# Performance work log

Measured on AMD Instinct MI355X. Metric: run time of the kernel, lower is better.

The kernel has to match this reference:

```python
"""Hybrid decoder trunk: DEPTH post-norm (DeepNorm) layers, each a macaron sandwich
  x <- LN(alpha*x + 0.5*SwiGLU_a(x))
  x <- LN(alpha*x + Mixer(x))
  x <- LN(alpha*x + 0.5*SwiGLU_b(x))
where Mixer is a Hymba-style set of parallel head groups reading the same normalised input:
  group A: forgetting attention (FoX) heads, cumulative log-forget-gate logit bias,
  group B: differential attention heads with ALiBi,
  group C: chunked causal spatial gating (gMLP SGU) heads,
all fed by ONE combined input projection and merged by concatenation into ONE output projection.
Input x: (BATCH, SEQ, D_MODEL) float32. Output: (BATCH, SEQ, D_MODEL).
Per-layer parameters are stacked along a leading DEPTH axis.
"""
import math
import jax, jax.numpy as jnp
from jax import lax

D_MODEL = 1024
BATCH = 8
SEQ = 4096
DEPTH = 2

HEAD_DIM = 64
FOX_HEADS = (3 * D_MODEL) // (8 * HEAD_DIM)
FOX_WIDTH = FOX_HEADS * HEAD_DIM
DIFF_QK_DIM = 32
DIFF_V_DIM = 2 * DIFF_QK_DIM
DIFF_HEADS = D_MODEL // (4 * DIFF_V_DIM)
DIFF_WIDTH = DIFF_HEADS * DIFF_V_DIM
SGU_HEAD_DIM = 64
SGU_WIDTH = D_MODEL - FOX_WIDTH - DIFF_WIDTH
SGU_HEADS = SGU_WIDTH // SGU_HEAD_DIM
CHUNK = 128
Q_BLOCK = 128
IN_COLS = 3 * FOX_WIDTH + FOX_HEADS + 3 * DIFF_WIDTH + 2 * SGU_WIDTH
D_FF = 2816
ALPHA = (2 * DEPTH) ** 0.25
BETA = (8 * DEPTH) ** -0.25
LN_EPS = 1e-5
NEG_INF = -1e30


def _layer_norm(x, g, b):
    xf = x.astype(jnp.float32)
    mu = jnp.mean(xf, axis=-1, keepdims=True)
    var = jnp.mean(jnp.square(xf - mu), axis=-1, keepdims=True)
    return ((xf - mu) * lax.rsqrt(var + LN_EPS)).astype(x.dtype) * g + b


def _swiglu(x, w_gate, w_up, w_down):
    return (jax.nn.silu(x @ w_gate) * (x @ w_up)) @ w_down


def _to_blocks(a):
    b, s = a.shape[0], a.shape[1]
    a = a.reshape((b, s // Q_BLOCK, Q_BLOCK) + a.shape[2:])
    return jnp.moveaxis(a, 1, 0)


def _from_blocks(a):
    a = jnp.moveaxis(a, 0, 1)
    return a.reshape((a.shape[0], a.shape[1] * a.shape[2]) + a.shape[3:])


def _forgetting_attention(q, k, v, log_f):
    seq = q.shape[1]
    scale = HEAD_DIM ** -0.5
    c = jnp.cumsum(log_f, axis=1)
    c_k = jnp.transpose(c, (0, 2, 1))
    k_pos = jnp.arange(seq)

    def block(args):
        q_blk, c_blk, i = args
        q_pos = i * Q_BLOCK + jnp.arange(Q_BLOCK)
        s = jnp.einsum('bqhd,bkhd->bhqk', q_blk, k, preferred_element_type=jnp.float32) * scale
        s = s + jnp.transpose(c_blk, (0, 2, 1))[..., None] - c_k[:, :, None, :]
        s = jnp.where(k_pos[None, :] <= q_pos[:, None], s, NEG_INF)
        p = jax.nn.softmax(s, axis=-1).astype(v.dtype)
        return jnp.einsum('bhqk,bkhd->bqhd', p, v)

    nb = seq // Q_BLOCK
    out = lax.map(block, (_to_blocks(q), _to_blocks(c), jnp.arange(nb)))
    return _from_blocks(out)


def _diff_attention(q, k, v, lam, lam_init, norm_g):
    seq = q.shape[1]
    scale = DIFF_QK_DIM ** -0.5
    slopes = 2.0 ** (-8.0 * jnp.arange(1, DIFF_HEADS + 1, dtype=jnp.float32) / DIFF_HEADS)
    k_pos = jnp.arange(seq)

    def block(args):
        q_blk, i = args
        q_pos = i * Q_BLOCK + jnp.arange(Q_BLOCK)
        dist = (q_pos[:, None] - k_pos[None, :]).astype(jnp.float32)
        s = jnp.einsum('bqhmd,bkhmd->bhmqk', q_blk, k, preferred_element_type=jnp.float32) * scale
        s = s - slopes[None, :, None, None, None] * dist[None, None, None]
        s = jnp.where(dist >= 0, s, NEG_INF)
        p = jax.nn.softmax(s, axis=-1)
        a = (p[:, :, 0] - lam * p[:, :, 1]).astype(v.dtype)
        return jnp.einsum('bhqk,bkhe->bqhe', a, v)

    nb = seq // Q_BLOCK
    o = _from_blocks(lax.map(block, (_to_blocks(q), jnp.arange(nb))))
    of = o.astype(jnp.float32)
    o = (of * lax.rsqrt(jnp.mean(jnp.square(of), axis=-1, keepdims=True) + LN_EPS)).astype(v.dtype)
    o = o * norm_g.reshape(DIFF_HEADS, DIFF_V_DIM)
    return o * (1.0 - lam_init)


def _chunked_spatial_gating(z, ln_g, ln_b, w_s, b_s):
    u, g = jnp.split(z, 2, axis=-1)
    g = _layer_norm(g, ln_g, ln_b)
    b, s, _ = g.shape
    g = g.reshape(b, s // CHUNK, CHUNK, SGU_HEADS, SGU_HEAD_DIM)
    w = jnp.tril(w_s)
    mixed = jnp.einsum('hts,bcshd->bcthd', w, g) + jnp.transpose(b_s)[None, None, :, :, None]
    return u * mixed.reshape(b, s, SGU_WIDTH)


def _hybrid_mixer(x, w_in, f_bias, lq1, lk1, lq2, lk2, lam_init, diff_norm_g,
                  sgu_ln_g, sgu_ln_b, sgu_w_s, sgu_b_s, w_out):
    b, s, _ = x.shape
    proj = x @ w_in
    i1 = 3 * FOX_WIDTH
    i2 = i1 + FOX_HEADS
    i3 = i2 + 3 * DIFF_WIDTH
    fox_qkv, fox_f, diff_qkv, sgu_z = jnp.split(proj, [i1, i2, i3], axis=-1)
    fq, fk, fv = [t.reshape(b, s, FOX_HEADS, HEAD_DIM) for t in jnp.split(fox_qkv, 3, axis=-1)]
    log_f = jax.nn.log_sigmoid(fox_f.astype(jnp.float32) + f_bias.astype(jnp.float32))
    y_fox = _forgetting_attention(fq, fk, fv, log_f).reshape(b, s, FOX_WIDTH)
    dq, dk, dv = jnp.split(diff_qkv, 3, axis=-1)
    dq = dq.reshape(b, s, DIFF_HEADS, 2, DIFF_QK_DIM)
    dk = dk.reshape(b, s, DIFF_HEADS, 2, DIFF_QK_DIM)
    dv = dv.reshape(b, s, DIFF_HEADS, DIFF_V_DIM)
    lam = (jnp.exp(jnp.sum(lq1.astype(jnp.float32) * lk1.astype(jnp.float32)))
           - jnp.exp(jnp.sum(lq2.astype(jnp.float32) * lk2.astype(jnp.float32))) + lam_init)
    y_diff = _diff_attention(dq, dk, dv, lam, lam_init, diff_norm_g).reshape(b, s, DIFF_WIDTH)
    y_sgu = _chunked_spatial_gating(jax.nn.gelu(sgu_z), sgu_ln_g, sgu_ln_b, sgu_w_s, sgu_b_s)
    return jnp.concatenate([y_fox, y_diff, y_sgu], axis=-1) @ w_out


def setup_inputs(seed: int = 0) -> dict:
    key = jax.random.key(seed)
    ks = jax.random.split(key, 32)
    L, D, F = DEPTH, D_MODEL, D_FF

    def nrm(k, shape, scale):
        return jax.random.normal(k, shape, jnp.float32) * scale

    def gain(k, shape):
        return 1.0 + nrm(k, shape, 0.02)

    return {
        'x': nrm(ks[0], (BATCH, SEQ, D), 1.0),
        'ffn_a_w_gate': nrm(ks[1], (L, D, F), D ** -0.5),
        'ffn_a_w_up': nrm(ks[2], (L, D, F), D ** -0.5),
        'ffn_a_w_down': nrm(ks[3], (L, F, D), BETA * F ** -0.5),
        'norm_a_g': gain(ks[4], (L, D)),
        'norm_a_b': nrm(ks[5], (L, D), 0.02),
        'w_in': nrm(ks[6], (L, D, IN_COLS), D ** -0.5),
        'fox_f_bias': jax.random.uniform(ks[7], (L, FOX_HEADS), jnp.float32, 1.0, 4.0),
        'diff_lambda_q1': nrm(ks[8], (L, DIFF_QK_DIM), 0.1),
        'diff_lambda_k1': nrm(ks[9], (L, DIFF_QK_DIM), 0.1),
        'diff_lambda_q2': nrm(ks[10], (L, DIFF_QK_DIM), 0.1),
        'diff_lambda_k2': nrm(ks[11], (L, DIFF_QK_DIM), 0.1),
        'diff_norm_g': gain(ks[12], (L, DIFF_WIDTH)),
        'sgu_norm_g': gain(ks[13], (L, SGU_WIDTH)),
        'sgu_norm_b': nrm(ks[14], (L, SGU_WIDTH), 0.02),
        'sgu_w_s': nrm(ks[15], (L, SGU_HEADS, CHUNK, CHUNK), CHUNK ** -0.5),
        'sgu_b_s': 1.0 + nrm(ks[16], (L, SGU_HEADS, CHUNK), 0.1),
        'w_out': nrm(ks[17], (L, D, D), BETA * D ** -0.5),
        'norm_m_g': gain(ks[18], (L, D)),
        'norm_m_b': nrm(ks[19], (L, D), 0.02),
        'ffn_b_w_gate': nrm(ks[20], (L, D, F), D ** -0.5),
        'ffn_b_w_up': nrm(ks[21], (L, D, F), D ** -0.5),
        'ffn_b_w_down': nrm(ks[22], (L, F, D), BETA * F ** -0.5),
        'norm_b_g': gain(ks[23], (L, D)),
        'norm_b_b': nrm(ks[24], (L, D), 0.02),
    }


def reference(x, ffn_a_w_gate, ffn_a_w_up, ffn_a_w_down, norm_a_g, norm_a_b,
              w_in, fox_f_bias, diff_lambda_q1, diff_lambda_k1, diff_lambda_q2, diff_lambda_k2,
              diff_norm_g, sgu_norm_g, sgu_norm_b, sgu_w_s, sgu_b_s, w_out, norm_m_g, norm_m_b,
              ffn_b_w_gate, ffn_b_w_up, ffn_b_w_down, norm_b_g, norm_b_b):
    h = x
    for l in range(DEPTH):
        lam_init = 0.8 - 0.6 * math.exp(-0.3 * l)
        h = _layer_norm(ALPHA * h + 0.5 * _swiglu(h, ffn_a_w_gate[l], ffn_a_w_up[l], ffn_a_w_down[l]),
                        norm_a_g[l], norm_a_b[l])
        m = _hybrid_mixer(h, w_in[l], fox_f_bias[l], diff_lambda_q1[l], diff_lambda_k1[l],
                          diff_lambda_q2[l], diff_lambda_k2[l], lam_init, diff_norm_g[l],
                          sgu_norm_g[l], sgu_norm_b[l], sgu_w_s[l], sgu_b_s[l], w_out[l])
        h = _layer_norm(ALPHA * h + m, norm_m_g[l], norm_m_b[l])
        h = _layer_norm(ALPHA * h + 0.5 * _swiglu(h, ffn_b_w_gate[l], ffn_b_w_up[l], ffn_b_w_down[l]),
                        norm_b_g[l], norm_b_b[l])
    return h
```

## Files before the change

kernel.hip:

```cpp
#include <hip/hip_runtime.h>
#include <hip/hip_cooperative_groups.h>
#include <cstdio>
#include <cstdint>
namespace cg = cooperative_groups;
namespace pg8 {
#define PG8_LAS __attribute__((address_space(3)))
typedef unsigned short bf16_t;
typedef short bf16x8 __attribute__((ext_vector_type(8)));
typedef float f32x4 __attribute__((ext_vector_type(4)));
typedef unsigned u32x4 __attribute__((ext_vector_type(4)));
constexpr int BM = 256, BK = 64, HALF = 128, HTB = HALF * BK * 2  , STAGE_BYTES = 8 * HTB, NXCD = 8, WGM = 8;

__host__ __device__ __forceinline__ int lds_byte(int r, int c) { const int st = (r >> 4) * 2 + (c >> 5), rr = r & 15, cc = c & 31, ob = rr * 64 + cc * 2; return st * 1024 + (ob ^ (((ob >> 9) & 1) << 5)); }
__host__ __device__ __forceinline__ void stage_rc(int b, int& R, int& C) { const int st = b / 1024, sb = b % 1024, swz = sb ^ (((sb >> 9) & 1) << 5); R = (st >> 1) * 16 + swz / 64; C = (st & 1) * 32 + (swz % 64) / 2; }
__host__ __device__ __forceinline__ int perm32(int rho) { const int n = rho >> 4, i = rho & 15; return 8 * (i >> 2) + 4 * n + (i & 3); }

struct Unit { int pm, pn; };
struct Gemm { const bf16_t* A; const bf16_t* Bt; int M, N, K; };

struct StaticOrder {
    int nM, nN, nwg, G, c;
    __host__ __device__ void init(int M, int N, int G_, int c_) { nM = M / BM; nN = N / BM; nwg = nM * nN; G = G_; c = c_; }
    __host__ __device__ bool next(int i, Unit& u) const {
        const long L = (long)i * G + c; if (L >= nwg) return false;
// ... 218 lines not shown
#pragma unroll
                        for (int m = 0; m < 4; ++m) {
                            const int row = row0 + ai * 128 + m * 16;
                            const f32x4 v0 = acc[ai][bj][m][0], v1 = acc[ai][bj][m][1];
#pragma unroll
                            for (int j = 0; j < 6; ++j) { const float xx = (j < 4 ? v0[j & 3] : v1[j & 3]) + fbias[j]; LF[(size_t)row * 8 + j] = (fminf(xx, 0.f) - log1pf(__expf(-fabsf(xx)))) * LOG2E; }
                        }
                }
            } else {
                const float sc = (blk < 3) ? 0.125f * LOG2E : ((blk == 9 || blk == 10) ? 0.17677669529663687f * LOG2E : 1.0f);
                const bool gel = (blk >= 15);
                const int col0 = blk * 128 + wc * 32 + 8 * fq;
#pragma unroll
                for (int ai = 0; ai < 2; ++ai)
#pragma unroll
                    for (int m = 0; m < 4; ++m) {
                        bf16_t* rowp = O + (size_t)(row0 + ai * 128 + m * 16) * NPROJ + col0;
                        f32x4 v0 = acc[ai][bj][m][0], v1 = acc[ai][bj][m][1];
                        if (gel) {
#pragma unroll
                            for (int j = 0; j < 4; ++j) { v0[j] = gelu_tanh_f(v0[j]); v1[j] = gelu_tanh_f(v1[j]); }
                        }
                        v0 = v0 * sc; v1 = v1 * sc;
                        u32x4 w; w.x = cvtpk(v0[0], v0[1]); w.y = cvtpk(v0[2], v0[3]); w.z = cvtpk(v1[0], v1[1]); w.w = cvtpk(v1[2], v1[3]);
                        *(u32x4*)rowp = w;
                    }
            }
        }
    }
};
struct EpiResid {
    static constexpr bool PERM = false, AFTER_DRAIN = false;
    const float* base; float* out; float ca, cb;
    __device__ __forceinline__ void operator()(const f32x4 (&acc)[2][2][4][2], const pg8::Unit& u, int wr, int wc, int fr, int fq) const {
        const int row0 = u.pm * 256 + wr * 64 + fr, col0 = u.pn * 256 + wc * 32 + 4 * fq;
#pragma unroll
        for (int ai = 0; ai < 2; ++ai)
#pragma unroll
            for (int m = 0; m < 4; ++m) {
                const size_t off = (size_t)(row0 + ai * 128 + m * 16) * DM + col0;
#pragma unroll
                for (int bj = 0; bj < 2; ++bj)
#pragma unroll
                    for (int n = 0; n < 2; ++n) {
                        const f32x4 bs = *(const f32x4*)(base + off + bj * 128 + n * 16);
                        *(f32x4*)(out + off + bj * 128 + n * 16) = bs * ca + acc[ai][bj][m][n] * cb;
                    }
            }
    }
};

__device__ __forceinline__ void p0_item(const float* W, int ldw, int K, int k0, int src0, int nvalid, bf16_t* WT, int drow0, LAS float* scr, int lane) {
    const int c32 = lane & 31; const bool ok = c32 < nvalid;
#pragma unroll 8
    for (int i = 0; i < 32; ++i) { const int kk = 2 * i + (lane >> 5); scr[kk * 33 + c32] = ok ? W[(size_t)(k0 + kk) * ldw + src0 + c32] : 0.f; }
    asm volatile("s_waitcnt lgkmcnt(0)" ::: "memory");
    const int c = lane & 7;
#pragma unroll
    for (int j = 0; j < 4; ++j) {
        const int n = (lane >> 3) + 8 * j; const LAS float* s = scr + (8 * c) * 33 + n;
        u32x4 o; o.x = cvtpk(s[0 * 33], s[1 * 33]); o.y = cvtpk(s[2 * 33], s[3 * 33]); o.z = cvtpk(s[4 * 33], s[5 * 33]); o.w = cvtpk(s[6 * 33], s[7 * 33]);
        *(u32x4*)(WT + (size_t)(drow0 + n) * K + k0 + 8 * c) = o;
    }
    asm volatile("s_waitcnt lgkmcnt(0)" ::: "memory");
}
__device__ __forceinline__ void prologue(PP p, LAS unsigned char* lds, int G) {
    int tid_ = threadIdx.x; asm volatile("" : "+v"(tid_)); const int tid = tid_, lane = tid & 63, wave = tid >> 6;
    LAS float* scr = (LAS float*)(lds + wave * 16384);
    const int gw = blockIdx.x * 8 + wave, NGW = G * 8;
    unsigned char* ws = p->ws;
    constexpr int I_G = 88 * 16, I_D = 44 * 32, I_IN = 88 * 16, I_OUT = 16 * 32;
    constexpr int PER_L = 6 * I_G + I_IN + I_OUT;
    static_assert(I_G == I_D, "items");
    for (int it = gw; it < DEPTH * PER_L; it += NGW) {
        const int l = it / PER_L; int r = it % PER_L;
        if (r < 6 * I_G) {
            const int w = r / I_G; r %= I_G; const int ab = w / 3, kind = w % 3;
            if (kind < 2) {
                const float* W = (ab == 0 ? (kind == 0 ? p->ffn_a_g : p->ffn_a_u) : (kind == 0 ? p->ffn_b_g : p->ffn_b_u)) + (size_t)l * DM * FF;
                bf16_t* WT = (bf16_t*)(ws + WS_WGU) + (size_t)(l * 2 + ab) * NGU * DM;
                const int kb = r / 88, nb = r % 88, n0 = 32 * nb;
                p0_item(W, FF, DM, 64 * kb, n0, 32, WT, (n0 / 128) * 256 + (n0 % 128) + kind * 128, scr, lane);
            } else {
                const float* W = (ab == 0 ? p->ffn_a_d : p->ffn_b_d) + (size_t)l * FF * DM;
                bf16_t* WT = (bf16_t*)(ws + WS_WD) + (size_t)(l * 2 + ab) * DM * FF;
                const int kb = r / 32, nb = r % 32;
                p0_item(W, DM, FF, 64 * kb, 32 * nb, 32, WT, 32 * nb, scr, lane);
            }
        } else if (r < 6 * I_G + I_IN) {
            r -= 6 * I_G;
            const float* W = p->w_in + (size_t)l * DM * IN_COLS; bf16_t* WT = (bf16_t*)(ws + WS_WIN) + (size_t)l * NPROJ * DM;
            const int kb = r / 88, db = r % 88, d0 = 32 * db;
            int src, nv;
            if (d0 < 1152) { src = d0; nv = 32; } else if (d0 < 2688) { src = d0 + 6; nv = 32; } else if (d0 == 2688) { src = 1152; nv = 6; } else { src = 0; nv = 0; }
            p0_item(W, IN_COLS, DM, 64 * kb, src, nv, WT, d0, scr, lane);
        } else {
            r -= 6 * I_G + I_IN;
            const float* W = p->w_out + (size_t)l * DM * DM; bf16_t* WT = (bf16_t*)(ws + WS_WOUT) + (size_t)l * DM * DM;
            const int kb = r / 32, nb = r % 32;
            p0_item(W, DM, DM, 64 * kb, 32 * nb, 32, WT, 32 * nb, scr, lane);
        }
    }
    {
        const size_t n4 = (size_t)T * DM / 4; bf16_t* hb = (bf16_t*)(ws + WS_HB);
        for (size_t i = (size_t)blockIdx.x * 512 + tid; i < n4; i += (size_t)G * 512) {
            const f32x4 v = ((const f32x4*)p->x)[i]; u32x2 o; o.x = cvtpk(v[0], v[1]); o.y = cvtpk(v[2], v[3]); ((u32x2*)hb)[i] = o;
        }
    }
    {
        bf16_t* wsg = (bf16_t*)(ws + WS_WSG); const int n = DEPTH * 6 * 128 * 128;
        for (int i = blockIdx.x * 512 + tid; i < n; i += G * 512) { const int s = i & 127, t = (i >> 7) & 127; const float v = (s <= t) ? p->sgu_w[i] : 0.f; wsg[i] = (bf16_t)(cvtpk(v, 0.f) & 0xffffu); }
    }
    if (blockIdx.x == 0 && tid < 64) {
        unsigned* ctl = (unsigned*)(ws + WS_CTL);
        if (tid < 16) ctl[tid] = 0u;
        for (int l = 0; l < DEPTH; ++l) {
            float a = (lane < 32) ? p->lq1[l * 32 + lane] * p->lk1[l * 32 + lane] : 0.f, b2 = (lane < 32) ? p->lq2[l * 32 + lane] * p->lk2[l * 32 + lane] : 0.f;
            a = wave_sum(a); b2 = wave_sum(b2);
            const float li = 0.8f - 0.6f * expf(-0.3f * (float)l);
            if (lane == 0) { ((float*)ctl)[32 + 2 * l] = expf(a) - expf(b2) + li; ((float*)ctl)[33 + 2 * l] = 1.0f - li; }
        }
    }
}

__device__ __forceinline__ void ln_phase(float* Y, bf16_t* hb, const float* g, const float* b, int G) {
    int tid_ = threadIdx.x; asm volatile("" : "+v"(tid_)); const int tid = tid_, lane = tid & 63, wave = tid >> 6;
    const int gw = blockIdx.x * 8 + wave, NGW = G * 8;
    f32x4 gg[4], bb[4];
#pragma unroll
    for (int j = 0; j < 4; ++j) { gg[j] = ((const f32x4*)g)[lane + 64 * j]; bb[j] = ((const f32x4*)b)[lane + 64 * j]; }
    for (int m = gw; m < T; m += NGW) {
        f32x4* yr = (f32x4*)(Y + (size_t)m * DM) + lane;
        f32x4 v[4]; float s = 0.f;
#pragma unroll
        for (int j = 0; j < 4; ++j) { v[j] = yr[64 * j]; s += (v[j][0] + v[j][1]) + (v[j][2] + v[j][3]); }
        const float mean = wave_sum(s) * (1.f / DM); float s2 = 0.f;
#pragma unroll
        for (int j = 0; j < 4; ++j) { v[j] = v[j] - mean; s2 += (v[j][0] * v[j][0] + v[j][1] * v[j][1]) + (v[j][2] * v[j][2] + v[j][3] * v[j][3]); }
        const float rstd = 1.f / sqrtf(wave_sum(s2) * (1.f / DM) + LN_EPS);
        u32x2* o8 = (u32x2*)(hb + (size_t)m * DM) + lane;
#pragma unroll
        for (int j = 0; j < 4; ++j) {
            const f32x4 o = v[j] * rstd * gg[j] + bb[j];
            yr[64 * j] = o; u32x2 w; w.x = cvtpk(o[0], o[1]); w.y = cvtpk(o[2], o[3]); o8[64 * j] = w;
        }
    }
}

__device__ __forceinline__ void scan_phase(const float* LF, float* C, LAS unsigned char* lds, int G) {
    int tid_ = threadIdx.x; asm volatile("" : "+v"(tid_)); const int tid = tid_, lane = tid & 63, wave = tid >> 6;
    LAS float* wtot = (LAS float*)lds;
    for (int bh = blockIdx.x; bh < BATCH * FOXH; bh += G) {
        const int b = bh / FOXH, h = bh % FOXH;
        float v[8]; float run = 0.f;
#pragma unroll
        for (int j = 0; j < 8; ++j) { run += LF[((size_t)b * SEQ + tid * 8 + j) * 8 + h]; v[j] = run; }
        float inc = run;
#pragma unroll
        for (int o = 1; o < 64; o <<= 1) { const float t = __shfl_up(inc, o); if (lane >= o) inc += t; }
        if (lane == 63) wtot[wave] = inc;
        __syncthreads();
        float base = inc - run;
        for (int w = 0; w < wave; ++w) base += wtot[w];
        float* c = C + (size_t)bh * SEQ + tid * 8;
        *(f32x4*)c = (f32x4){v[0] + base, v[1] + base, v[2] + base, v[3] + base};
        *(f32x4*)(c + 4) = (f32x4){v[4] + base, v[5] + base, v[6] + base, v[7] + base};
        __syncthreads();
    }
}
constexpr int AK_OFF = 0, AK_BUF = 64 * 144, AV_OFF = 2 * AK_BUF, AV_BUF = 8192, AC_OFF = AV_OFF + 2 * AV_BUF, AC_BUF = 256;
__device__ __forceinline__ v4i16_t tr_read(const LAS unsigned char* p) { return __builtin_amdgcn_ds_read_tr16_b64_v4i16((LAS v4i16_t*)p); }
__device__ __forceinline__ float swap_max(float v) { auto rr = __builtin_amdgcn_permlane32_swap(__float_as_uint(v), __float_as_uint(v), false, false); return fmaxf(__uint_as_float(rr[0]), __uint_as_float(rr[1])); }
__device__ __forceinline__ float swap_sum(float v) { auto rr = __builtin_amdgcn_permlane32_swap(__float_as_uint(v), __float_as_uint(v), false, false); return __uint_as_float(rr[0]) + __uint_as_float(rr[1]); }

__device__ __forceinline__ void softmax_pv(f32x16& p0, f32x16& p1, float& m, float& l, f32x16 (&o)[2], const LAS unsigned char* vb) {
    float mx = fmaxf(p0[0], p1[0]);
#pragma unroll
    for (int r = 1; r < 16; ++r) mx = fmaxf(mx, fmaxf(p0[r], p1[r]));
    mx = swap_max(mx);
    float mn = fmaxf(m, mx); mn = (mn == -INFINITY) ? 0.f : mn;
    const float alpha = __builtin_amdgcn_exp2f(m - mn); m = mn;
    float s = 0.f;
#pragma unroll
    for (int r = 0; r < 16; ++r) { p0[r] = __builtin_amdgcn_exp2f(p0[r] - mn); p1[r] = __builtin_amdgcn_exp2f(p1[r] - mn); s += p0[r] + p1[r]; }
    l = l * alpha + s;
#pragma unroll
    for (int r = 0; r < 16; ++r) { o[0][r] *= alpha; o[1][r] *= alpha; }
    u32x4 pw[4];
    pw[0] = (u32x4){cvtpk(p0[0], p0[1]), cvtpk(p0[2], p0[3]), cvtpk(p0[4], p0[5]), cvtpk(p0[6], p0[7])};
    pw[1] = (u32x4){cvtpk(p0[8], p0[9]), cvtpk(p0[10], p0[11]), cvtpk(p0[12], p0[13]), cvtpk(p0[14], p0[15])};
    pw[2] = (u32x4){cvtpk(p1[0], p1[1]), cvtpk(p1[2], p1[3]), cvtpk(p1[4], p1[5]), cvtpk(p1[6], p1[7])};
    pw[3] = (u32x4){cvtpk(p1[8], p1[9]), cvtpk(p1[10], p1[11]), cvtpk(p1[12], p1[13]), cvtpk(p1[14], p1[15])};
#pragma unroll
    for (int dt = 0; dt < 2; ++dt)
#pragma unroll
        for (int ks = 0; ks < 4; ++ks) {
            const v4i16_t lo = tr_read(vb + dt * 4096 + ks * 1024), hi4 = tr_read(vb + dt * 4096 + ks * 1024 + 512);
            const bf16x8 vf = (bf16x8){lo[0], lo[1], lo[2], lo[3], hi4[0], hi4[1], hi4[2], hi4[3]};
            o[dt] = __builtin_amdgcn_mfma_f32_32x32x16_bf16(vf, __builtin_bit_cast(bf16x8, pw[ks]), o[dt], 0, 0, 0);
        }
}

template <bool DIFF>
__device__ __forceinline__ void attn_unit(LAS unsigned char* lds, const bf16_t* proj, const float* Cs, bf16_t* Ymix, int b, int h, int qb, float lam, float onemli, const float* dng) {
    int tid_ = threadIdx.x; asm volatile("" : "+v"(tid_)); const int tid = tid_, lane = tid & 63, r32 = lane & 31, hi = lane >> 5, wid = __builtin_amdgcn_readfirstlane(tid >> 6);
    const size_t rowbase = (size_t)b * SEQ;
    const int q0w = qb * 256 + wid * 32, qpos = q0w + r32;
    const int qcol = (DIFF ? PJ_DQ : PJ_FQ) + h * 64, kcol = (DIFF ? PJ_DK : PJ_FK) + h * 64, vcol = (DIFF ? PJ_DV : PJ_FV) + h * 64, ocol = (DIFF ? 384 : 0) + h * 64;
    bf16x8 qr[4];
#pragma unroll
    for (int d0 = 0; d0 < 4; ++d0) qr[d0] = *(const bf16x8*)(proj + (rowbase + qpos) * NPROJ + qcol + d0 * 16 + hi * 8);
    const float* Crow = Cs + (size_t)(b * FOXH + h) * SEQ;
    float cq = 0.f, sl2 = 0.f;
    if (!DIFF) cq = Crow[qpos]; else sl2 = exp2f(-2.0f * (float)(h + 1)) * LOG2E;
    float m0 = -INFINITY, l0 = 0.f, m1 = -INFINITY, l1 = 0.f;
    f32x16 oa[2], ob[2];
    oa[0] = f32x16{}; oa[1] = f32x16{}; ob[0] = f32x16{}; ob[1] = f32x16{};
    const int NT = 4 * (qb + 1);
    const int srow = tid >> 3, sch = tid & 7;
    const bf16_t* kg = proj + (rowbase + srow) * NPROJ + kcol + sch * 8;
    const bf16_t* vg = proj + (rowbase + srow) * NPROJ + vcol + sch * 8;
    const int kst = AK_OFF + srow * 144 + sch * 16, vst = AV_OFF + (sch >> 2) * 4096 + srow * 64 + (sch & 3) * 16;
    u32x4 kreg = *(const u32x4*)kg, vreg = *(const u32x4*)vg; float creg = 0.f;
    if (!DIFF) { if (tid < 64) creg = Crow[tid]; }
    *(LAS u32x4*)(lds + kst) = kreg; *(LAS u32x4*)(lds + vst) = vreg;
    if (!DIFF) { if (tid < 64) *(LAS float*)(lds + AC_OFF + tid * 4) = creg; }
    __syncthreads();
    const LAS unsigned char* kb0 = lds + AK_OFF + r32 * 144 + hi * 16;
    const LAS unsigned char* vb0 = lds + AV_OFF + (4 * hi + ((lane & 15) >> 2)) * 64 + ((lane >> 4) & 1) * 32 + (lane & 3) * 8;
    for (int t = 0; t < NT; ++t) {
        const int buf = t & 1, kv0 = t * 64;
        if (t + 1 < NT) {
            kreg = *(const u32x4*)(kg + (size_t)(kv0 + 64) * NPROJ); vreg = *(const u32x4*)(vg + (size_t)(kv0 + 64) * NPROJ);
            if (!DIFF) { if (tid < 64) creg = Crow[kv0 + 64 + tid]; }
        }
        if (kv0 <= q0w + 31) {
            const bool need_mask = (kv0 + 63 > q0w);
            const LAS unsigned char* kb = kb0 + buf * AK_BUF;
            const LAS unsigned char* vb = vb0 + buf * AV_BUF;
            if (!DIFF) {
                f32x16 p0, p1;
                const LAS float* ck = (const LAS float*)(lds + AC_OFF + buf * AC_BUF);
#pragma unroll
                for (int g = 0; g < 4; ++g) {
                    const f32x4 c0 = *(const LAS f32x4*)(ck + 8 * g + 4 * hi), c1 = *(const LAS f32x4*)(ck + 32 + 8 * g + 4 * hi);
#pragma unroll
                    for (int j = 0; j < 4; ++j) { p0[4 * g + j] = cq - c0[j]; p1[4 * g + j] = cq - c1[j]; }
                }
#pragma unroll
                for (int d0 = 0; d0 < 4; ++d0) {
                    const bf16x8 k0 = *(const LAS bf16x8*)(kb + d0 * 32), k1 = *(const LAS bf16x8*)(kb + 32 * 144 + d0 * 32);
                    p0 = __builtin_amdgcn_mfma_f32_32x32x16_bf16(k0, qr[d0], p0, 0, 0, 0);
                    p1 = __builtin_amdgcn_mfma_f32_32x32x16_bf16(k1, qr[d0], p1, 0, 0, 0);
                }
                if (need_mask) {
#pragma unroll
                    for (int r = 0; r < 16; ++r) { const int kv = kv0 + (r & 3) + 8 * (r >> 2) + 4 * hi; if (kv > qpos) p0[r] = -INFINITY; if (kv + 32 > qpos) p1[r] = -INFINITY; }
                }
                softmax_pv(p0, p1, m0, l0, oa, vb);
            } else {
#pragma unroll
                for (int mp = 0; mp < 2; ++mp) {
                    f32x16 p0, p1;
                    const float bq = sl2 * (float)(kv0 + 4 * hi - qpos);
#pragma unroll
                    for (int r = 0; r < 16; ++r) { const float off = (float)((r & 3) + 8 * (r >> 2)); p0[r] = fmaf(sl2, off, bq); p1[r] = fmaf(sl2, off + 32.f, bq); }
#pragma unroll
                    for (int d0 = 0; d0 < 2; ++d0) {
                        const bf16x8 k0 = *(const LAS bf16x8*)(kb + (2 * mp + d0) * 32), k1 = *(const LAS bf16x8*)(kb + 32 * 144 + (2 * mp + d0) * 32);
                        p0 = __builtin_amdgcn_mfma_f32_32x32x16_bf16(k0, qr[2 * mp + d0], p0, 0, 0, 0);
                        p1 = __builtin_amdgcn_mfma_f32_32x32x16_bf16(k1, qr[2 * mp + d0], p1, 0, 0, 0);
                    }
                    if (need_mask) {
#pragma unroll
                        for (int r = 0; r < 16; ++r) { const int kv = kv0 + (r & 3) + 8 * (r >> 2) + 4 * hi; if (kv > qpos) p0[r] = -INFINITY; if (kv + 32 > qpos) p1[r] = -INFINITY; }
                    }
                    if (mp == 0) softmax_pv(p0, p1, m0, l0, oa, vb); else softmax_pv(p0, p1, m1, l1, ob, vb);
                }
            }
        }
        if (t + 1 < NT) {
            const int nb = buf ^ 1;
            *(LAS u32x4*)(lds + kst + nb * AK_BUF) = kreg; *(LAS u32x4*)(lds + vst + nb * AV_BUF) = vreg;
            if (!DIFF) { if (tid < 64) *(LAS float*)(lds + AC_OFF + nb * AC_BUF + tid * 4) = creg; }
        }
        __syncthreads();
    }
    bf16_t* orow = Ymix + (rowbase + qpos) * DM + ocol;
    if (!DIFF) {
        const float inv = 1.0f / swap_sum(l0);
#pragma unroll
        for (int dt = 0; dt < 2; ++dt)
#pragma unroll
            for (int g = 0; g < 4; ++g) {
                u32x2 w; w.x = cvtpk(oa[dt][4 * g] * inv, oa[dt][4 * g + 1] * inv); w.y = cvtpk(oa[dt][4 * g + 2] * inv, oa[dt][4 * g + 3] * inv);
                *(u32x2*)(orow + 32 * dt + 8 * g + 4 * hi) = w;
            }
    } else {
        const float i0 = 1.0f / swap_sum(l0), i1 = lam / swap_sum(l1);
        float ss = 0.f;
#pragma unroll
        for (int dt = 0; dt < 2; ++dt)
#pragma unroll
            for (int r = 0; r < 16; ++r) { const float x = oa[dt][r] * i0 - ob[dt][r] * i1; oa[dt][r] = x; ss += x * x; }
        ss = swap_sum(ss);
        const float rs = (1.0f / sqrtf(ss * (1.0f / 64.0f) + LN_EPS)) * onemli;
#pragma unroll
        for (int dt = 0; dt < 2; ++dt)
#pragma unroll
            for (int g = 0; g < 4; ++g) {
                const f32x4 gg = *(const f32x4*)(dng + h * 64 + 32 * dt + 8 * g + 4 * hi);
                u32x2 w; w.x = cvtpk(oa[dt][4 * g] * rs * gg[0], oa[dt][4 * g + 1] * rs * gg[1]); w.y = cvtpk(oa[dt][4 * g + 2] * rs * gg[2], oa[dt][4 * g + 3] * rs * gg[3]);
                *(u32x2*)(orow + 32 * dt + 8 * g + 4 * hi) = w;
            }
    }
}

__device__ __forceinline__ void sgu_unit(LAS unsigned char* lds, const bf16_t* proj, bf16_t* Ymix, size_t tok0, const bf16_t* wsg, const float* lng, const float* lnb, const float* bs) {
    int tid_ = threadIdx.x; asm volatile("" : "+v"(tid_)); const int tid = tid_, lane = tid & 63, r32 = lane & 31, hi = lane >> 5, wid = __builtin_amdgcn_readfirstlane(tid >> 6);
    {
        const int row = tid >> 2, part = tid & 3;
        const bf16_t* src = proj + (tok0 + row) * NPROJ + PJ_SG + part * 96;
        u32x4 ch[12]; float s = 0.f, s2 = 0.f;
#pragma unroll
        for (int c = 0; c < 12; ++c) {
            ch[c] = *(const u32x4*)(src + c * 8);
#pragma unroll
            for (int j = 0; j < 4; ++j) { const unsigned w = ch[c][j]; const float a = __uint_as_float(w << 16), bq = __uint_as_float(w & 0xffff0000u); s += a + bq; s2 += a * a + bq * bq; }
        }
        s += __shfl_xor(s, 1); s += __shfl_xor(s, 2); s2 += __shfl_xor(s2, 1); s2 += __shfl_xor(s2, 2);
        const float mean = s * (1.0f / 384.0f); const float var = fmaxf(s2 * (1.0f / 384.0f) - mean * mean, 0.f);
        const float rstd = 1.0f / sqrtf(var + LN_EPS);
#pragma unroll
        for (int c = 0; c < 12; ++c) {
            const int col = part * 96 + c * 8;
            const f32x4 g0 = *(const f32x4*)(lng + col), g1 = *(const f32x4*)(lng + col + 4), b0 = *(const f32x4*)(lnb + col), b1 = *(const f32x4*)(lnb + col + 4);
            float v[8];
#pragma unroll
            for (int j = 0; j < 4; ++j) { const unsigned w = ch[c][j]; v[2 * j] = __uint_as_float(w << 16); v[2 * j + 1] = __uint_as_float(w & 0xffff0000u); }
            u32x4 o;
            o.x = cvtpk((v[0] - mean) * rstd * g0[0] + b0[0], (v[1] - mean) * rstd * g0[1] + b0[1]);
            o.y = cvtpk((v[2] - mean) * rstd * g0[2] + b0[2], (v[3] - mean) * rstd * g0[3] + b0[3]);
            o.z = cvtpk((v[4] - mean) * rstd * g1[0] + b1[0], (v[5] - mean) * rstd * g1[1] + b1[1]);
            o.w = cvtpk((v[6] - mean) * rstd * g1[2] + b1[2], (v[7] - mean) * rstd * g1[3] + b1[3]);
            *(LAS u32x4*)(lds + (col >> 5) * 8192 + row * 64 + (col & 31) * 2) = o;
        }
    }
    __syncthreads();
    const int tt = wid & 3, dt = wid >> 2;
    const LAS unsigned char* gb0 = lds + (8 * hi + ((lane & 15) >> 2)) * 64 + ((lane >> 4) & 1) * 32 + (lane & 3) * 8;
    for (int hh = 0; hh < SGUH; ++hh) {
        f32x16 acc = f32x16{};
        const bf16_t* wrow = wsg + ((size_t)hh * 128 + 32 * tt + r32) * 128 + 8 * hi;
        const LAS unsigned char* gb = gb0 + (2 * hh + dt) * 8192;
        for (int ks = 0; ks < 2 * (tt + 1); ++ks) {
            const bf16x8 a = *(const bf16x8*)(wrow + 16 * ks);
            const v4i16_t lo = tr_read(gb + ks * 1024), hi4 = tr_read(gb + ks * 1024 + 256);
            const bf16x8 bfr = (bf16x8){lo[0], lo[1], lo[2], lo[3], hi4[0], hi4[1], hi4[2], hi4[3]};
            acc = __builtin_amdgcn_mfma_f32_32x32x16_bf16(a, bfr, acc, 0, 0, 0);
        }
        const int col = hh * 64 + 32 * dt + r32;
#pragma unroll
        for (int r = 0; r < 16; ++r) {
            const int t = 32 * tt + (r & 3) + 8 * (r >> 2) + 4 * hi;
            const float mixed = acc[r] + bs[hh * 128 + t];
            const float uu = bf2f(proj[(tok0 + t) * NPROJ + PJ_SU + col]);
            Ymix[(tok0 + t) * DM + 640 + col] = (bf16_t)(cvtpk(uu * mixed, 0.f) & 0xffffu);
        }
    }
    __syncthreads();
}

constexpr int N_ATT_UNITS = 16 * 80, N_MIX_UNITS = N_ATT_UNITS + BATCH * (SEQ / 128);
__device__ __forceinline__ void mixer_phase(PP p, LAS unsigned char* lds, int l) {
    unsigned char* ws = p->ws;
    unsigned* ctl = (unsigned*)(ws + WS_CTL);
    const bf16_t* proj = (const bf16_t*)(ws + WS_HID); bf16_t* Ymix = (bf16_t*)(ws + WS_YMIX); const float* Cs = (const float*)(ws + WS_C);
    const float lam = ((const float*)ctl)[32 + 2 * l], onemli = ((const float*)ctl)[33 + 2 * l];
    volatile LAS unsigned* sw = (volatile LAS unsigned*)(lds + LDS_SCHED);
    for (;;) {
        if (threadIdx.x == 0) sw[0] = atomicAdd(ctl + l, 1u);
        __syncthreads();
        const unsigned u = sw[0];
        __syncthreads();
        if (u >= (unsigned)N_MIX_UNITS) break;
        if (u < (unsigned)N_ATT_UNITS) {
            const int qb = 15 - (int)(u / 80u), j = (int)(u % 80u);
            if (j < 32) attn_unit<true>(lds, proj, Cs, Ymix, j >> 2, j & 3, qb, lam, onemli, p->diff_norm_g + l * 256);
            else { const int bh = j - 32; attn_unit<false>(lds, proj, Cs, Ymix, bh / FOXH, bh % FOXH, qb, 0.f, 0.f, nullptr); }
        } else {
            const int c = (int)u - N_ATT_UNITS;
            sgu_unit(lds, proj, Ymix, (size_t)c * 128, (const bf16_t*)(ws + WS_WSG) + (size_t)l * 6 * 128 * 128, p->sgu_ng + l * 384, p->sgu_nb + l * 384, p->sgu_b + l * 768);
        }
    }
}
template <class Epi>
__device__ __forceinline__ void run_gemm(LAS unsigned char* lds, const bf16_t* A, const bf16_t* Bt, int N, int K, const Epi& E, int G) {
    pg8::Gemm g{A, Bt, T, N, K}; pg8::StaticOrder S; S.init(T, N, G, (int)blockIdx.x);
    pg8::gemm_phase<Epi, pg8::StaticOrder, true, true>(lds, g, S, E);
}

__global__ void __launch_bounds__(512, 2) fwd_megakernel(Params p) {
    extern __shared__ __attribute__((aligned(16))) unsigned char lds_raw[];
    LAS unsigned char* lds = (LAS unsigned char*)lds_raw;
    cg::grid_group grid = cg::this_grid();
#define PARG() parg()
#define GSZ() ((int)gridDim.x)
#define WGU(q, l, ab) ((const bf16_t*)((q)->ws + WS_WGU) + (size_t)((l) * 2 + (ab)) * NGU * DM)
#define WDN(q, l, ab) ((const bf16_t*)((q)->ws + WS_WD) + (size_t)((l) * 2 + (ab)) * DM * FF)
    prologue(PARG(), lds, GSZ());
    grid.sync();
#pragma nounroll
    for (int l = 0; l < DEPTH; ++l) {
        { PP q = PARG(); EpiSwiGLU E{(bf16_t*)(q->ws + WS_HID)}; run_gemm(lds, (const bf16_t*)(q->ws + WS_HB), WGU(q, l, 0), NGU, DM, E, GSZ()); }
        grid.sync();
        { PP q = PARG(); EpiResid E{l == 0 ? q->x : q->out, q->out, ALPHA, 0.5f}; run_gemm(lds, (const bf16_t*)(q->ws + WS_HID), WDN(q, l, 0), DM, FF, E, GSZ()); }
        grid.sync();
        { PP q = PARG(); ln_phase(q->out, (bf16_t*)(q->ws + WS_HB), q->norm_a_g + l * DM, q->norm_a_b + l * DM, GSZ()); }
        grid.sync();
        { PP q = PARG(); EpiProj E{(bf16_t*)(q->ws + WS_HID), (float*)(q->ws + WS_LF), q->f_bias + l * FOXH};
          run_gemm(lds, (const bf16_t*)(q->ws + WS_HB), (const bf16_t*)(q->ws + WS_WIN) + (size_t)l * NPROJ * DM, NPROJ, DM, E, GSZ()); }
        grid.sync();
        { PP q = PARG(); scan_phase((const float*)(q->ws + WS_LF), (float*)(q->ws + WS_C), lds, GSZ()); }
        grid.sync();
        mixer_phase(PARG(), lds, l);
        grid.sync();
        { PP q = PARG(); EpiResid E{q->out, q->out, ALPHA, 1.0f}; run_gemm(lds, (const bf16_t*)(q->ws + WS_YMIX), (const bf16_t*)(q->ws + WS_WOUT) + (size_t)l * DM * DM, DM, DM, E, GSZ()); }
        grid.sync();
        { PP q = PARG(); ln_phase(q->out, (bf16_t*)(q->ws + WS_HB), q->norm_m_g + l * DM, q->norm_m_b + l * DM, GSZ()); }
        grid.sync();
        { PP q = PARG(); EpiSwiGLU E{(bf16_t*)(q->ws + WS_HID)}; run_gemm(lds, (const bf16_t*)(q->ws + WS_HB), WGU(q, l, 1), NGU, DM, E, GSZ()); }
        grid.sync();
        { PP q = PARG(); EpiResid E{q->out, q->out, ALPHA, 0.5f}; run_gemm(lds, (const bf16_t*)(q->ws + WS_HID), WDN(q, l, 1), DM, FF, E, GSZ()); }
        grid.sync();
        { PP q = PARG(); ln_phase(q->out, (bf16_t*)(q->ws + WS_HB), q->norm_b_g + l * DM, q->norm_b_b + l * DM, GSZ()); }
        if (l + 1 < DEPTH) grid.sync();
    }
}

extern "C" void kernel_launch(void* const* d_in, const int* in_sizes, int n_in, void* d_out, int out_size, void* d_ws, size_t ws_size, hipStream_t stream) {
    static int grid_blocks = 0;
    if (grid_blocks == 0) {
        if (n_in != 25 || in_sizes[0] != T * DM || out_size != T * DM || ws_size < WS_END) { fprintf(stderr, "kernel_launch: unexpected shapes (n_in %d, in0 %d, out %d, ws %zu)\n", n_in, n_in > 0 ? in_sizes[0] : -1, out_size, ws_size); grid_blocks = -1; return; }
        int dev = 0, cus = 0, per_cu = 0;
// ... 17 lines not shown
```

Baseline: 4.687 ms.

## Pipeline attention K/V loads via direct-to-LDS, lazy softmax rescale, batch LN rows

The attention inner loop now walks KV tiles in reverse through a 4-slot ring. Tiles are loaded straight from global memory into swizzled LDS with global_load_lds and waited on with vmcnt, replacing the register-staged double buffer. The online softmax only rescales when the running max grows past a threshold, and uses max3 reductions. LayerNorm handles four rows per wave, the input conversion and weight-transpose prologue batch their loads, and the SGU unit preloads weight fragments and vectorises its epilogue. SGU units are also scheduled before attention units. The lazy rescale risks numerical drift, and the hand-placed waits and nops are fragile.

```diff
diff --git a/kernel.hip b/kernel.hip
--- a/kernel.hip
+++ b/kernel.hip
@@ -294,8 +294,11 @@
 
 __device__ __forceinline__ void p0_item(const float* W, int ldw, int K, int k0, int src0, int nvalid, bf16_t* WT, int drow0, LAS float* scr, int lane) {
     const int c32 = lane & 31; const bool ok = c32 < nvalid;
-#pragma unroll 8
-    for (int i = 0; i < 32; ++i) { const int kk = 2 * i + (lane >> 5); scr[kk * 33 + c32] = ok ? W[(size_t)(k0 + kk) * ldw + src0 + c32] : 0.f; }
+    float wv[32];
+#pragma unroll
+    for (int i = 0; i < 32; ++i) { const int kk = 2 * i + (lane >> 5); wv[i] = ok ? W[(size_t)(k0 + kk) * ldw + src0 + c32] : 0.f; }
+#pragma unroll
+    for (int i = 0; i < 32; ++i) { const int kk = 2 * i + (lane >> 5); scr[kk * 33 + c32] = wv[i]; }
     asm volatile("s_waitcnt lgkmcnt(0)" ::: "memory");
     const int c = lane & 7;
 #pragma unroll
@@ -345,8 +348,13 @@
     }
     {
         const size_t n4 = (size_t)T * DM / 4; bf16_t* hb = (bf16_t*)(ws + WS_HB);
-        for (size_t i = (size_t)blockIdx.x * 512 + tid; i < n4; i += (size_t)G * 512) {
-            const f32x4 v = ((const f32x4*)p->x)[i]; u32x2 o; o.x = cvtpk(v[0], v[1]); o.y = cvtpk(v[2], v[3]); ((u32x2*)hb)[i] = o;
+        const size_t stride = (size_t)G * 512;
+        for (size_t i = (size_t)blockIdx.x * 512 + tid; i < n4; i += 4 * stride) {
+            f32x4 v[4];
+#pragma unroll
+            for (int j = 0; j < 4; ++j) v[j] = (i + j * stride < n4) ? ((const f32x4*)p->x)[i + j * stride] : (f32x4){0.f, 0.f, 0.f, 0.f};
+#pragma unroll
+            for (int j = 0; j < 4; ++j) if (i + j * stride < n4) { u32x2 o; o.x = cvtpk(v[j][0], v[j][1]); o.y = cvtpk(v[j][2], v[j][3]); ((u32x2*)hb)[i + j * stride] = o; }
         }
     }
     {
@@ -371,20 +379,28 @@
     f32x4 gg[4], bb[4];
 #pragma unroll
     for (int j = 0; j < 4; ++j) { gg[j] = ((const f32x4*)g)[lane + 64 * j]; bb[j] = ((const f32x4*)b)[lane + 64 * j]; }
-    for (int m = gw; m < T; m += NGW) {
-        f32x4* yr = (f32x4*)(Y + (size_t)m * DM) + lane;
-        f32x4 v[4]; float s = 0.f;
-#pragma unroll
-        for (int j = 0; j < 4; ++j) { v[j] = yr[64 * j]; s += (v[j][0] + v[j][1]) + (v[j][2] + v[j][3]); }
-        const float mean = wave_sum(s) * (1.f / DM); float s2 = 0.f;
-#pragma unroll
-        for (int j = 0; j < 4; ++j) { v[j] = v[j] - mean; s2 += (v[j][0] * v[j][0] + v[j][1] * v[j][1]) + (v[j][2] * v[j][2] + v[j][3] * v[j][3]); }
-        const float rstd = 1.f / sqrtf(wave_sum(s2) * (1.f / DM) + LN_EPS);
-        u32x2* o8 = (u32x2*)(hb + (size_t)m * DM) + lane;
-#pragma unroll
-        for (int j = 0; j < 4; ++j) {
-            const f32x4 o = v[j] * rstd * gg[j] + bb[j];
-            yr[64 * j] = o; u32x2 w; w.x = cvtpk(o[0], o[1]); w.y = cvtpk(o[2], o[3]); o8[64 * j] = w;
+    for (int m0 = gw * 4; m0 < T; m0 += NGW * 4) {
+        f32x4 v[4][4];
+#pragma unroll
+        for (int rr = 0; rr < 4; ++rr) { const f32x4* yr = (const f32x4*)(Y + (size_t)(m0 + rr) * DM) + lane;
+#pragma unroll
+            for (int j = 0; j < 4; ++j) v[rr][j] = yr[64 * j]; }
+#pragma unroll
+        for (int rr = 0; rr < 4; ++rr) {
+            float s = 0.f;
+#pragma unroll
+            for (int j = 0; j < 4; ++j) s += (v[rr][j][0] + v[rr][j][1]) + (v[rr][j][2] + v[rr][j][3]);
+            const float mean = wave_sum(s) * (1.f / DM); float s2 = 0.f;
+#pragma unroll
+            for (int j = 0; j < 4; ++j) { v[rr][j] = v[rr][j] - mean; s2 += (v[rr][j][0] * v[rr][j][0] + v[rr][j][1] * v[rr][j][1]) + (v[rr][j][2] * v[rr][j][2] + v[rr][j][3] * v[rr][j][3]); }
+            const float rstd = 1.f / sqrtf(wave_sum(s2) * (1.f / DM) + LN_EPS);
+            f32x4* yr = (f32x4*)(Y + (size_t)(m0 + rr) * DM) + lane;
+            u32x2* o8 = (u32x2*)(hb + (size_t)(m0 + rr) * DM) + lane;
+#pragma unroll
+            for (int j = 0; j < 4; ++j) {
+                const f32x4 o = v[rr][j] * rstd * gg[j] + bb[j];
+                yr[64 * j] = o; u32x2 w; w.x = cvtpk(o[0], o[1]); w.y = cvtpk(o[2], o[3]); o8[64 * j] = w;
+            }
         }
     }
 }
@@ -410,24 +426,36 @@
         __syncthreads();
     }
 }
-constexpr int AK_OFF = 0, AK_BUF = 64 * 144, AV_OFF = 2 * AK_BUF, AV_BUF = 8192, AC_OFF = AV_OFF + 2 * AV_BUF, AC_BUF = 256;
+constexpr int ANS = 4, AK_OFF = 0, AK_BUF = 8192, AV_OFF = ANS * AK_BUF, AV_BUF = 8192, AC_OFF = AV_OFF + ANS * AV_BUF, AC_BUF = 256;
 __device__ __forceinline__ v4i16_t tr_read(const LAS unsigned char* p) { return __builtin_amdgcn_ds_read_tr16_b64_v4i16((LAS v4i16_t*)p); }
 __device__ __forceinline__ float swap_max(float v) { auto rr = __builtin_amdgcn_permlane32_swap(__float_as_uint(v), __float_as_uint(v), false, false); return fmaxf(__uint_as_float(rr[0]), __uint_as_float(rr[1])); }
 __device__ __forceinline__ float swap_sum(float v) { auto rr = __builtin_amdgcn_permlane32_swap(__float_as_uint(v), __float_as_uint(v), false, false); return __uint_as_float(rr[0]) + __uint_as_float(rr[1]); }
 
-__device__ __forceinline__ void softmax_pv(f32x16& p0, f32x16& p1, float& m, float& l, f32x16 (&o)[2], const LAS unsigned char* vb) {
-    float mx = fmaxf(p0[0], p1[0]);
-#pragma unroll
-    for (int r = 1; r < 16; ++r) mx = fmaxf(mx, fmaxf(p0[r], p1[r]));
-    mx = swap_max(mx);
-    float mn = fmaxf(m, mx); mn = (mn == -INFINITY) ? 0.f : mn;
-    const float alpha = __builtin_amdgcn_exp2f(m - mn); m = mn;
-    float s = 0.f;
-#pragma unroll
-    for (int r = 0; r < 16; ++r) { p0[r] = __builtin_amdgcn_exp2f(p0[r] - mn); p1[r] = __builtin_amdgcn_exp2f(p1[r] - mn); s += p0[r] + p1[r]; }
-    l = l * alpha + s;
-#pragma unroll
-    for (int r = 0; r < 16; ++r) { o[0][r] *= alpha; o[1][r] *= alpha; }
+__device__ __forceinline__ float max3f(float a, float b, float c) { float r; asm("v_max3_f32 %0, %1, %2, %3" : "=v"(r) : "v"(a), "v"(b), "v"(c)); return r; }
+__device__ __forceinline__ float fadd_s(float a, float b) { float r; asm("v_add_f32_e32 %0, %1, %2" : "=v"(r) : "v"(a), "v"(b)); return r; }
+constexpr float ATT_THR = 10.0f;
+__device__ __forceinline__ void softmax_pv(f32x16& p0, f32x16& p1, float& mhat, float& l, bool& started, f32x16 (&o)[2], const LAS unsigned char* vb) {
+    float a = max3f(p0[0], p0[1], p1[0]), b = max3f(p0[2], p0[3], p1[1]); a = max3f(a, p1[2], p1[3]);
+#pragma unroll
+    for (int r = 4; r < 16; r += 4) { a = max3f(a, p0[r], p0[r + 1]); b = max3f(b, p0[r + 2], p0[r + 3]); a = max3f(a, p1[r], p1[r + 1]); b = max3f(b, p1[r + 2], p1[r + 3]); }
+    const float rm = swap_max(fmaxf(a, b));
+    if (!started) {
+        mhat = rm; started = true;
+#pragma unroll
+        for (int r = 0; r < 16; ++r) { p0[r] -= rm; p1[r] -= rm; }
+    } else if (__any(rm > ATT_THR)) {
+        const float dl = fmaxf(rm, 0.f); mhat += dl;
+        const float f = __builtin_amdgcn_exp2f(-dl); l *= f;
+#pragma unroll
+        for (int r = 0; r < 16; ++r) { p0[r] -= dl; p1[r] -= dl; o[0][r] *= f; o[1][r] *= f; }
+    }
+    float s0 = 0.f, s1 = 0.f;
+#pragma unroll
+    for (int r = 0; r < 16; ++r) { p0[r] = __builtin_amdgcn_exp2f(p0[r]); p1[r] = __builtin_amdgcn_exp2f(p1[r]); }
+    asm volatile("s_nop 0" : "+v"(p0), "+v"(p1));
+#pragma unroll
+    for (int r = 0; r < 16; ++r) { s0 = fadd_s(s0, p0[r]); s1 = fadd_s(s1, p1[r]); }
+    l += s0 + s1;
     u32x4 pw[4];
     pw[0] = (u32x4){cvtpk(p0[0], p0[1]), cvtpk(p0[2], p0[3]), cvtpk(p0[4], p0[5]), cvtpk(p0[6], p0[7])};
     pw[1] = (u32x4){cvtpk(p0[8], p0[9]), cvtpk(p0[10], p0[11]), cvtpk(p0[12], p0[13]), cvtpk(p0[14], p0[15])};
@@ -455,79 +483,80 @@
     const float* Crow = Cs + (size_t)(b * FOXH + h) * SEQ;
     float cq = 0.f, sl2 = 0.f;
     if (!DIFF) cq = Crow[qpos]; else sl2 = exp2f(-2.0f * (float)(h + 1)) * LOG2E;
-    float m0 = -INFINITY, l0 = 0.f, m1 = -INFINITY, l1 = 0.f;
+    float m0 = 0.f, l0 = 0.f, m1 = 0.f, l1 = 0.f; bool st0 = false, st1 = false;
     f32x16 oa[2], ob[2];
     oa[0] = f32x16{}; oa[1] = f32x16{}; ob[0] = f32x16{}; ob[1] = f32x16{};
     const int NT = 4 * (qb + 1);
-    const int srow = tid >> 3, sch = tid & 7;
-    const bf16_t* kg = proj + (rowbase + srow) * NPROJ + kcol + sch * 8;
-    const bf16_t* vg = proj + (rowbase + srow) * NPROJ + vcol + sch * 8;
-    const int kst = AK_OFF + srow * 144 + sch * 16, vst = AV_OFF + (sch >> 2) * 4096 + srow * 64 + (sch & 3) * 16;
-    u32x4 kreg = *(const u32x4*)kg, vreg = *(const u32x4*)vg; float creg = 0.f;
-    if (!DIFF) { if (tid < 64) creg = Crow[tid]; }
-    *(LAS u32x4*)(lds + kst) = kreg; *(LAS u32x4*)(lds + vst) = vreg;
-    if (!DIFF) { if (tid < 64) *(LAS float*)(lds + AC_OFF + tid * 4) = creg; }
-    __syncthreads();
-    const LAS unsigned char* kb0 = lds + AK_OFF + r32 * 144 + hi * 16;
+    const int krow = 8 * wid + (lane >> 3);
+    const bf16_t* kg = proj + (rowbase + krow) * NPROJ + kcol + (((lane & 7) ^ ((krow >> 1) & 7)) * 8);
+    const bf16_t* vg = proj + (rowbase + 16 * (wid & 3) + (lane >> 2)) * NPROJ + vcol + ((wid >> 2) * 4 + (lane & 3)) * 8;
+    const float* cgp = Crow + lane;
+#define ATT_ISSUE(it_) do { const int t_ = NT - 1 - (it_), sl_ = (it_) & 3; const size_t go_ = (size_t)t_ * 64 * NPROJ; \
+        if (!DIFF) __builtin_amdgcn_global_load_lds((const unsigned*)(cgp + t_ * 64), (LAS unsigned*)(lds + AC_OFF + sl_ * AC_BUF), 4, 0, 0); \
+        __builtin_amdgcn_global_load_lds((const unsigned*)(kg + go_), (LAS unsigned*)(lds + AK_OFF + sl_ * AK_BUF + wid * 1024), 16, 0, 0); \
+        __builtin_amdgcn_global_load_lds((const unsigned*)(vg + go_), (LAS unsigned*)(lds + AV_OFF + sl_ * AV_BUF + wid * 1024), 16, 0, 0); } while (0)
+#define ATT_WAIT(n) asm volatile("s_waitcnt vmcnt(" #n ")" ::: "memory")
+    ATT_ISSUE(0); ATT_ISSUE(1); ATT_ISSUE(2);
+    int koff[4];
+#pragma unroll
+    for (int d0 = 0; d0 < 4; ++d0) koff[d0] = AK_OFF + r32 * 128 + (((2 * d0 + hi) ^ ((r32 >> 1) & 7)) << 4);
     const LAS unsigned char* vb0 = lds + AV_OFF + (4 * hi + ((lane & 15) >> 2)) * 64 + ((lane >> 4) & 1) * 32 + (lane & 3) * 8;
-    for (int t = 0; t < NT; ++t) {
-        const int buf = t & 1, kv0 = t * 64;
-        if (t + 1 < NT) {
-            kreg = *(const u32x4*)(kg + (size_t)(kv0 + 64) * NPROJ); vreg = *(const u32x4*)(vg + (size_t)(kv0 + 64) * NPROJ);
-            if (!DIFF) { if (tid < 64) creg = Crow[kv0 + 64 + tid]; }
-        }
+    for (int it = 0; it < NT; ++it) {
+        const int t = NT - 1 - it, sl = it & 3, kv0 = t * 64;
+        if (t >= 2) { if (DIFF) ATT_WAIT(4); else ATT_WAIT(6); } else if (t == 1) { if (DIFF) ATT_WAIT(2); else ATT_WAIT(3); } else ATT_WAIT(0);
+        __builtin_amdgcn_s_barrier(); asm volatile("" ::: "memory");
+        if (it + 3 < NT) ATT_ISSUE(it + 3);
         if (kv0 <= q0w + 31) {
             const bool need_mask = (kv0 + 63 > q0w);
-            const LAS unsigned char* kb = kb0 + buf * AK_BUF;
-            const LAS unsigned char* vb = vb0 + buf * AV_BUF;
+            const LAS unsigned char* kb = lds + sl * AK_BUF;
+            const LAS unsigned char* vb = vb0 + sl * AV_BUF;
             if (!DIFF) {
                 f32x16 p0, p1;
-                const LAS float* ck = (const LAS float*)(lds + AC_OFF + buf * AC_BUF);
+                const LAS float* ck = (const LAS float*)(lds + AC_OFF + sl * AC_BUF); const float cqm = cq - m0;
 #pragma unroll
                 for (int g = 0; g < 4; ++g) {
                     const f32x4 c0 = *(const LAS f32x4*)(ck + 8 * g + 4 * hi), c1 = *(const LAS f32x4*)(ck + 32 + 8 * g + 4 * hi);
 #pragma unroll
-                    for (int j = 0; j < 4; ++j) { p0[4 * g + j] = cq - c0[j]; p1[4 * g + j] = cq - c1[j]; }
+                    for (int j = 0; j < 4; ++j) { p0[4 * g + j] = cqm - c0[j]; p1[4 * g + j] = cqm - c1[j]; }
                 }
 #pragma unroll
                 for (int d0 = 0; d0 < 4; ++d0) {
-                    const bf16x8 k0 = *(const LAS bf16x8*)(kb + d0 * 32), k1 = *(const LAS bf16x8*)(kb + 32 * 144 + d0 * 32);
+                    const bf16x8 k0 = *(const LAS bf16x8*)(kb + koff[d0]), k1 = *(const LAS bf16x8*)(kb + koff[d0] + 4096);
                     p0 = __builtin_amdgcn_mfma_f32_32x32x16_bf16(k0, qr[d0], p0, 0, 0, 0);
                     p1 = __builtin_amdgcn_mfma_f32_32x32x16_bf16(k1, qr[d0], p1, 0, 0, 0);
                 }
+                asm volatile("s_nop 15\n\ts_nop 7" : "+v"(p0), "+v"(p1));
                 if (need_mask) {
 #pragma unroll
                     for (int r = 0; r < 16; ++r) { const int kv = kv0 + (r & 3) + 8 * (r >> 2) + 4 * hi; if (kv > qpos) p0[r] = -INFINITY; if (kv + 32 > qpos) p1[r] = -INFINITY; }
                 }
-                softmax_pv(p0, p1, m0, l0, oa, vb);
+                softmax_pv(p0, p1, m0, l0, st0, oa, vb);
             } else {
 #pragma unroll
                 for (int mp = 0; mp < 2; ++mp) {
                     f32x16 p0, p1;
-                    const float bq = sl2 * (float)(kv0 + 4 * hi - qpos);
+                    const float bq = sl2 * (float)(kv0 + 4 * hi - qpos) - (mp == 0 ? m0 : m1);
 #pragma unroll
                     for (int r = 0; r < 16; ++r) { const float off = (float)((r & 3) + 8 * (r >> 2)); p0[r] = fmaf(sl2, off, bq); p1[r] = fmaf(sl2, off + 32.f, bq); }
 #pragma unroll
                     for (int d0 = 0; d0 < 2; ++d0) {
-                        const bf16x8 k0 = *(const LAS bf16x8*)(kb + (2 * mp + d0) * 32), k1 = *(const LAS bf16x8*)(kb + 32 * 144 + (2 * mp + d0) * 32);
+                        const bf16x8 k0 = *(const LAS bf16x8*)(kb + koff[2 * mp + d0]), k1 = *(const LAS bf16x8*)(kb + koff[2 * mp + d0] + 4096);
                         p0 = __builtin_amdgcn_mfma_f32_32x32x16_bf16(k0, qr[2 * mp + d0], p0, 0, 0, 0);
                         p1 = __builtin_amdgcn_mfma_f32_32x32x16_bf16(k1, qr[2 * mp + d0], p1, 0, 0, 0);
                     }
+                    asm volatile("s_nop 15\n\ts_nop 7" : "+v"(p0), "+v"(p1));
                     if (need_mask) {
 #pragma unroll
                         for (int r = 0; r < 16; ++r) { const int kv = kv0 + (r & 3) + 8 * (r >> 2) + 4 * hi; if (kv > qpos) p0[r] = -INFINITY; if (kv + 32 > qpos) p1[r] = -INFINITY; }
                     }
-                    if (mp == 0) softmax_pv(p0, p1, m0, l0, oa, vb); else softmax_pv(p0, p1, m1, l1, ob, vb);
+                    if (mp == 0) softmax_pv(p0, p1, m0, l0, st0, oa, vb); else softmax_pv(p0, p1, m1, l1, st1, ob, vb);
                 }
             }
         }
-        if (t + 1 < NT) {
-            const int nb = buf ^ 1;
-            *(LAS u32x4*)(lds + kst + nb * AK_BUF) = kreg; *(LAS u32x4*)(lds + vst + nb * AV_BUF) = vreg;
-            if (!DIFF) { if (tid < 64) *(LAS float*)(lds + AC_OFF + nb * AC_BUF + tid * 4) = creg; }
-        }
-        __syncthreads();
-    }
+        asm volatile("s_waitcnt lgkmcnt(0)" ::: "memory");
+    }
+#undef ATT_ISSUE
+#undef ATT_WAIT
     bf16_t* orow = Ymix + (rowbase + qpos) * DM + ocol;
     if (!DIFF) {
         const float inv = 1.0f / swap_sum(l0);
@@ -591,29 +620,37 @@
     __syncthreads();
     const int tt = wid & 3, dt = wid >> 2;
     const LAS unsigned char* gb0 = lds + (8 * hi + ((lane & 15) >> 2)) * 64 + ((lane >> 4) & 1) * 32 + (lane & 3) * 8;
+    const int trow = 32 * tt + r32;
     for (int hh = 0; hh < SGUH; ++hh) {
         f32x16 acc = f32x16{};
-        const bf16_t* wrow = wsg + ((size_t)hh * 128 + 32 * tt + r32) * 128 + 8 * hi;
+        const bf16_t* wrow = wsg + ((size_t)hh * 128 + trow) * 128 + 8 * hi;
         const LAS unsigned char* gb = gb0 + (2 * hh + dt) * 8192;
-        for (int ks = 0; ks < 2 * (tt + 1); ++ks) {
-            const bf16x8 a = *(const bf16x8*)(wrow + 16 * ks);
-            const v4i16_t lo = tr_read(gb + ks * 1024), hi4 = tr_read(gb + ks * 1024 + 256);
-            const bf16x8 bfr = (bf16x8){lo[0], lo[1], lo[2], lo[3], hi4[0], hi4[1], hi4[2], hi4[3]};
-            acc = __builtin_amdgcn_mfma_f32_32x32x16_bf16(a, bfr, acc, 0, 0, 0);
-        }
-        const int col = hh * 64 + 32 * dt + r32;
-#pragma unroll
-        for (int r = 0; r < 16; ++r) {
-            const int t = 32 * tt + (r & 3) + 8 * (r >> 2) + 4 * hi;
-            const float mixed = acc[r] + bs[hh * 128 + t];
-            const float uu = bf2f(proj[(tok0 + t) * NPROJ + PJ_SU + col]);
-            Ymix[(tok0 + t) * DM + 640 + col] = (bf16_t)(cvtpk(uu * mixed, 0.f) & 0xffffu);
+        bf16x8 wf[8];
+#pragma unroll
+        for (int ks = 0; ks < 8; ++ks) wf[ks] = (ks < 2 * (tt + 1)) ? *(const bf16x8*)(wrow + 16 * ks) : (bf16x8){0, 0, 0, 0, 0, 0, 0, 0};
+#pragma unroll
+        for (int ks = 0; ks < 8; ++ks) {
+            if (ks < 2 * (tt + 1)) {
+                const v4i16_t lo = tr_read(gb + ks * 1024), hi4 = tr_read(gb + ks * 1024 + 256);
+                const bf16x8 gf = (bf16x8){lo[0], lo[1], lo[2], lo[3], hi4[0], hi4[1], hi4[2], hi4[3]};
+                acc = __builtin_amdgcn_mfma_f32_32x32x16_bf16(gf, wf[ks], acc, 0, 0, 0);
+            }
+        }
+        const float bsv = bs[hh * 128 + trow];
+        const bf16_t* up = proj + (tok0 + trow) * NPROJ + PJ_SU + hh * 64 + 32 * dt + 4 * hi;
+        bf16_t* op = Ymix + (tok0 + trow) * DM + 640 + hh * 64 + 32 * dt + 4 * hi;
+#pragma unroll
+        for (int g = 0; g < 4; ++g) {
+            const u32x2 uu = *(const u32x2*)(up + 8 * g);
+            const float u0 = __uint_as_float(uu.x << 16), u1 = __uint_as_float(uu.x & 0xffff0000u), u2 = __uint_as_float(uu.y << 16), u3 = __uint_as_float(uu.y & 0xffff0000u);
+            u32x2 w; w.x = cvtpk(u0 * (acc[4 * g] + bsv), u1 * (acc[4 * g + 1] + bsv)); w.y = cvtpk(u2 * (acc[4 * g + 2] + bsv), u3 * (acc[4 * g + 3] + bsv));
+            *(u32x2*)(op + 8 * g) = w;
         }
     }
     __syncthreads();
 }
 
-constexpr int N_ATT_UNITS = 16 * 80, N_MIX_UNITS = N_ATT_UNITS + BATCH * (SEQ / 128);
+constexpr int N_ATT_UNITS = 16 * 80, N_SGU_UNITS = BATCH * (SEQ / 128), N_MIX_UNITS = N_ATT_UNITS + N_SGU_UNITS;
 __device__ __forceinline__ void mixer_phase(PP p, LAS unsigned char* lds, int l) {
     unsigned char* ws = p->ws;
     unsigned* ctl = (unsigned*)(ws + WS_CTL);
@@ -626,12 +663,12 @@
         const unsigned u = sw[0];
         __syncthreads();
         if (u >= (unsigned)N_MIX_UNITS) break;
-        if (u < (unsigned)N_ATT_UNITS) {
-            const int qb = 15 - (int)(u / 80u), j = (int)(u % 80u);
+        if (u >= (unsigned)N_SGU_UNITS) {
+            const unsigned ua = u - N_SGU_UNITS; const int qb = 15 - (int)(ua / 80u), j = (int)(ua % 80u);
             if (j < 32) attn_unit<true>(lds, proj, Cs, Ymix, j >> 2, j & 3, qb, lam, onemli, p->diff_norm_g + l * 256);
             else { const int bh = j - 32; attn_unit<false>(lds, proj, Cs, Ymix, bh / FOXH, bh % FOXH, qb, 0.f, 0.f, nullptr); }
         } else {
-            const int c = (int)u - N_ATT_UNITS;
+            const int c = (int)u;
             sgu_unit(lds, proj, Ymix, (size_t)c * 128, (const bf16_t*)(ws + WS_WSG) + (size_t)l * 6 * 128 * 128, p->sgu_ng + l * 384, p->sgu_nb + l * 384, p->sgu_b + l * 768);
         }
     }
```

New measurement: 4.488 ms. 1.04x faster.
